# Optimization experiments

Hardware: AMD Instinct MI355X
Metric: run time of the kernel (lower is better)

## Reference

```python
"""Hybrid bidirectional encoder layer: parallel differential-attention and Fourier-mixing branches merged by per-channel sigmoid gates, followed by a squared-ReLU MLP.

Inputs:  x_prompt (BATCH, SEQ, D_MODEL), x_sample (DEC_BATCH, DEC_SEQ, D_MODEL), per-layer weights stacked on a leading DEPTH axis.
Outputs: (y_prompt (BATCH, SEQ, D_MODEL), y_sample (DEC_BATCH, DEC_SEQ, D_MODEL)).
"""
import math
import jax, jax.numpy as jnp
from jax import lax

D_MODEL = 1024
BATCH = 16
SEQ = 2048
DEPTH = 1
DEC_BATCH = 8
DEC_SEQ = 2048

N_HEADS = 8
HEAD_DIM = 64
V_HEAD_DIM = 2 * HEAD_DIM
QK_WIDTH = 2 * N_HEADS * HEAD_DIM
V_WIDTH = N_HEADS * V_HEAD_DIM
N_FOURIER_GROUPS = 4
FOURIER_GROUP = 128
FOURIER_WIDTH = N_FOURIER_GROUPS * FOURIER_GROUP
IN_WIDTH = 2 * QK_WIDTH + V_WIDTH + FOURIER_WIDTH
N_BRANCHES = 2
D_FF = 4 * D_MODEL
ROPE_THETA = 10000.0
Q_BLOCK = 128
EPS = 1e-6
LAMBDA_STD = 0.1


def rmsnorm(x, g):
    xf = x.astype(jnp.float32)
    y = xf * lax.rsqrt(jnp.mean(xf * xf, axis=-1, keepdims=True) + EPS)
    return (y * g.astype(jnp.float32)).astype(x.dtype)


def rope(x):
    S, Dh = x.shape[2], x.shape[3]
    half = Dh // 2
    freqs = ROPE_THETA ** (-jnp.arange(half, dtype=jnp.float32) * 2.0 / Dh)
    ang = jnp.arange(S, dtype=jnp.float32)[:, None] * freqs[None, :]
    cos, sin = jnp.cos(ang), jnp.sin(ang)
    xf = x.astype(jnp.float32)
    x1, x2 = xf[..., :half], xf[..., half:]
    out = jnp.concatenate([x1 * cos - x2 * sin, x2 * cos + x1 * sin], axis=-1)
    return out.astype(x.dtype)


def diff_attention(q, k, v, lam):
    B, H2, S, Dh = q.shape
    nb = S // Q_BLOCK
    qb = q.reshape(B, H2, nb, Q_BLOCK, Dh).transpose(2, 0, 1, 3, 4)
    scale = Dh ** -0.5

    def block(qblk):
        s = jnp.einsum('bhqd,bhkd->bhqk', qblk, k, preferred_element_type=jnp.float32) * scale
        p = jax.nn.softmax(s, axis=-1).reshape(B, N_HEADS, 2, Q_BLOCK, S)
        a = p[:, :, 0] - lam * p[:, :, 1]
        return jnp.einsum('bhqk,bhkd->bhqd', a.astype(v.dtype), v)

    o = lax.map(block, qb)
    return o.transpose(1, 2, 0, 3, 4).reshape(B, N_HEADS, S, V_HEAD_DIM)


def encoder_layer(x, lambda_init, g_mix, w_in, g_q, g_k, lam_q1, lam_k1, lam_q2, lam_k2,
                  g_sub, w_attn_br, w_four_br, w_gate, b_gate, w_out, g_mlp, w_up, w_down):
    B, S, _ = x.shape
    h = rmsnorm(x, g_mix)
    proj = h @ w_in
    q, k, v, f = jnp.split(proj, [QK_WIDTH, 2 * QK_WIDTH, 2 * QK_WIDTH + V_WIDTH], axis=-1)

    q = rmsnorm(q.reshape(B, S, 2 * N_HEADS, HEAD_DIM), g_q).transpose(0, 2, 1, 3)
    k = rmsnorm(k.reshape(B, S, 2 * N_HEADS, HEAD_DIM), g_k).transpose(0, 2, 1, 3)
    q, k = rope(q), rope(k)
    v = v.reshape(B, S, N_HEADS, V_HEAD_DIM).transpose(0, 2, 1, 3)
    lam = (jnp.exp(jnp.sum(lam_q1.astype(jnp.float32) * lam_k1.astype(jnp.float32)))
           - jnp.exp(jnp.sum(lam_q2.astype(jnp.float32) * lam_k2.astype(jnp.float32)))
           + lambda_init)
    o = diff_attention(q, k, v, lam)
    o = rmsnorm(o, g_sub) * (1.0 - lambda_init)
    o = o.transpose(0, 2, 1, 3).reshape(B, S, V_WIDTH)
    attn_out = o @ w_attn_br

    fg = f.reshape(B, S, N_FOURIER_GROUPS, FOURIER_GROUP).astype(jnp.float32)
    fr = jnp.real(jnp.fft.fft2(fg, axes=(1, 3), norm='ortho')).astype(x.dtype)
    four_out = fr.reshape(B, S, FOURIER_WIDTH) @ w_four_br

    gates = jax.nn.sigmoid((h @ w_gate + b_gate).astype(jnp.float32)).astype(x.dtype)
    gates = gates.reshape(B, S, N_BRANCHES, D_MODEL)
    mixed = gates[:, :, 0] * attn_out + gates[:, :, 1] * four_out
    x = x + mixed @ w_out

    h2 = rmsnorm(x, g_mlp)
    u = jnp.square(jax.nn.relu(h2 @ w_up))
    return x + u @ w_down


def setup_inputs(seed: int = 0) -> dict:
    key = jax.random.key(seed)
    ks = jax.random.split(key, 20)
    f32 = jnp.float32

    def nrm(k, shape, scale):
        return jax.random.normal(k, shape, f32) * scale

    def gain(k, shape):
        return 1.0 + 0.02 * jax.random.normal(k, shape, f32)

    L = DEPTH
    return {
        "x_prompt": jax.random.normal(ks[0], (BATCH, SEQ, D_MODEL), f32),
        "x_sample": jax.random.normal(ks[1], (DEC_BATCH, DEC_SEQ, D_MODEL), f32),
        "g_mix": gain(ks[2], (L, D_MODEL)),
        "w_in": nrm(ks[3], (L, D_MODEL, IN_WIDTH), D_MODEL ** -0.5),
        "g_q": gain(ks[4], (L, HEAD_DIM)),
        "g_k": gain(ks[5], (L, HEAD_DIM)),
        "lam_q1": nrm(ks[6], (L, HEAD_DIM), LAMBDA_STD),
        "lam_k1": nrm(ks[7], (L, HEAD_DIM), LAMBDA_STD),
        "lam_q2": nrm(ks[8], (L, HEAD_DIM), LAMBDA_STD),
        "lam_k2": nrm(ks[9], (L, HEAD_DIM), LAMBDA_STD),
        "g_sub": gain(ks[10], (L, V_HEAD_DIM)),
        "w_attn_br": nrm(ks[11], (L, V_WIDTH, D_MODEL), V_WIDTH ** -0.5),
        "w_four_br": nrm(ks[12], (L, FOURIER_WIDTH, D_MODEL), FOURIER_WIDTH ** -0.5),
        "w_gate": nrm(ks[13], (L, D_MODEL, N_BRANCHES * D_MODEL), D_MODEL ** -0.5),
        "b_gate": nrm(ks[14], (L, N_BRANCHES * D_MODEL), 0.02),
        "w_out": nrm(ks[15], (L, D_MODEL, D_MODEL), D_MODEL ** -0.5),
        "g_mlp": gain(ks[16], (L, D_MODEL)),
        "w_up": nrm(ks[17], (L, D_MODEL, D_FF), D_MODEL ** -0.5),
        "w_down": nrm(ks[18], (L, D_FF, D_MODEL), D_FF ** -0.5),
    }


def reference(x_prompt, x_sample, g_mix, w_in, g_q, g_k, lam_q1, lam_k1, lam_q2, lam_k2,
              g_sub, w_attn_br, w_four_br, w_gate, b_gate, w_out, g_mlp, w_up, w_down):
    yp, ys = x_prompt, x_sample
    for l in range(DEPTH):
        lambda_init = 0.8 - 0.6 * math.exp(-0.3 * l)
        params = (g_mix[l], w_in[l], g_q[l], g_k[l], lam_q1[l], lam_k1[l], lam_q2[l], lam_k2[l],
                  g_sub[l], w_attn_br[l], w_four_br[l], w_gate[l], b_gate[l], w_out[l],
                  g_mlp[l], w_up[l], w_down[l])
        yp = encoder_layer(yp, lambda_init, *params)
        ys = encoder_layer(ys, lambda_init, *params)
    return (yp, ys)
```

## Files before the change

kernel.hip:

```cpp
#include <hip/hip_runtime.h>
#include <hip/hip_cooperative_groups.h>
#include <hip/hip_bf16.h>
#include <cstdio>
#include <cstdint>
namespace cg = cooperative_groups;

#ifndef MK_N_LAUNCHES
#define MK_N_LAUNCHES 1
#endif

#ifndef REP_P0
#define REP_P0 1
#endif
#ifndef REP_P1A
#define REP_P1A 1
#endif
#ifndef REP_P1B
#define REP_P1B 1
#endif
#ifndef REP_DFT
#define REP_DFT 1
#endif
#ifndef REP_P3
#define REP_P3 1
// ... 15 lines not shown

constexpr int DM = 1024, SEQ = 2048, NBATCH = 24, NB_PROMPT = 16, M = NBATCH * SEQ;
constexpr int NH = 8, HD = 64, FF = 4096, FW = 512;
constexpr int N1 = 5120;
constexpr float EPS = 1e-6f;
constexpr float LAMBDA_INIT = 0.2f;
constexpr float C2 = 0.125f * 1.4426950408889634f;

constexpr size_t MiB = 1u << 20;
constexpr size_t WS_CTL = 0;
constexpr size_t WS_SSQ = 1 * MiB;
constexpr size_t WS_WUP = 2 * MiB, WS_WDN = 10 * MiB;
constexpr size_t WS_XB = 18 * MiB;
constexpr size_t WS_QO = 114 * MiB;
constexpr size_t WS_K = 210 * MiB;
constexpr size_t WS_V = 306 * MiB;
constexpr size_t WS_FT = 402 * MiB;
constexpr size_t WS_W1 = 450 * MiB;
constexpr size_t WS_DFT = 461 * MiB;
constexpr size_t WS_WMIX = 477 * MiB;
constexpr size_t WS_WOUT = 481 * MiB;
constexpr size_t WS_ROPE = 483 * MiB;
constexpr size_t WS_U = 114 * MiB;
constexpr size_t WS_END = 498 * MiB;

constexpr int RING_BYTES = 131072;
constexpr int LDS_BYTES = 147456;

namespace pg8 {
constexpr int BM = 256, BK = 64, HALF = 128, HTB = HALF * BK * 2, NXCD = 8, WGM = 8;
__host__ __device__ __forceinline__ int lds_byte(int r, int c) { const int st = (r >> 4) * 2 + (c >> 5), rr = r & 15, cc = c & 31, ob = rr * 64 + cc * 2; return st * 1024 + (ob ^ (((ob >> 9) & 1) << 5)); }
__host__ __device__ __forceinline__ void stage_rc(int b, int& R, int& C) { const int st = b / 1024, sb = b % 1024, swz = sb ^ (((sb >> 9) & 1) << 5); R = (st >> 1) * 16 + swz / 64; C = (st & 1) * 32 + (swz % 64) / 2; }
__host__ __device__ __forceinline__ int perm32(int rho) { const int n = rho >> 4, i = rho & 15; return 8 * (i >> 2) + 4 * n + (i & 3); }

struct Unit { int pm, pn, pb; };
struct Gemm { const bf16_t* A; const bf16_t* Bt; int lda, ldb, K; size_t bsA, bsB; const bf16_t* A2; int ksplit; int hB, tB, adiv; const bf16_t* Bt2 = nullptr; };

struct StaticOrder {
    int nM, nN, nwg, G, c;
    __device__ void init(int nM_, int nN_, int nB_, int G_, int c_) { nM = nM_; nN = nN_; nwg = nM_ * nN_ * nB_; G = G_; c = c_; }
    __device__ bool next(int i, Unit& u) const {
        const long L = (long)i * G + c; if (L >= nwg) return false;
        int wgid = (int)L; { const int q = nwg / NXCD, r = nwg % NXCD, xcd = wgid % NXCD, off = wgid / NXCD; wgid = (xcd < r ? xcd * (q + 1) : r * (q + 1) + (xcd - r) * q) + off; }
        const int per = nM * nN; u.pb = wgid / per; const int id = wgid % per;
        const int nig = WGM * nN, gid = id / nig, fm = gid * WGM, gsz = (nM - fm) < WGM ? (nM - fm) : WGM;
        u.pm = fm + ((id % nig) % gsz); u.pn = (id % nig) / gsz; return true;
    }
// ... 13 lines not shown
template <class Epi, bool ALIGN_EPI, bool SPLITA>
__device__ __forceinline__ void gemm_phase(LAS unsigned char* lds, const Gemm g, const StaticOrder& S, const Epi& E) {
    int tid = threadIdx.x; asm volatile("" : "+v"(tid));
    const int wid = __builtin_amdgcn_readfirstlane(tid >> 6), lane = tid & 63, wr = wid >> 2, wc = wid & 3, fr = lane & 15, fq = lane >> 4;
    const int K = g.K, nt = K / BK;
    unsigned voffA[2], voffB[2];
#pragma unroll
    for (int i = 0; i < 2; ++i) { int R, C; stage_rc(tid * 16 + i * 8192, R, C); const int Rb = (R & ~31) + perm32(R & 31);
        voffA[i] = (unsigned)(R * g.lda + C) * 2u; voffB[i] = (unsigned)(Rb * g.ldb + C) * 2u; }
    const size_t kstep = (size_t)(BK * 2);
    const size_t hstepA = (size_t)HALF * g.lda * 2, hstepB = (size_t)g.hB * g.ldb * 2;
    const size_t tstepA = 2 * hstepA, tstepB = (size_t)g.tB * g.ldb * 2;
    [[maybe_unused]] unsigned voffAm[2] = {0u, 0u};
    if constexpr (SPLITA) {
#pragma unroll
        for (int i = 0; i < 2; ++i) { int R, C; stage_rc(tid * 16 + i * 8192, R, C); voffAm[i] = (unsigned)((HALF - 1 - R) * g.lda + C) * 2u; }
    }
    auto kofs = [&](int t) -> size_t { if constexpr (Epi::KBLK) return (size_t)(t >> 2) * (BM * BM * 2) + (size_t)(t & 3) * kstep; else return (size_t)t * kstep; };
    auto mirrored = [&](const Unit& u) -> bool { return SPLITA && (u.pm & 4) != 0; };
    auto baseA1 = [&](const Unit& u) -> const char* {
        if (SPLITA && (u.pm & 4)) return (const char*)g.A + ((size_t)(u.pm & ~7) * BM + (size_t)(2048 - BM * (u.pm & 7) - (HALF - 1))) * g.lda * 2;
        if constexpr (Epi::KBLK) return (const char*)g.A + (size_t)u.pm * ((size_t)BM * g.K * 2);
        return (const char*)g.A + (size_t)u.pm * tstepA + (size_t)(u.pb / g.adiv) * g.bsA * 2; };
    auto baseB = [&](const Unit& u) -> const char* { return (const char*)g.Bt + (size_t)u.pn * tstepB + (size_t)u.pb * g.bsB * 2; };
    const unsigned ldsw = (unsigned)wid * 1024u;
    const int aoff = lds_byte(wr * 64 + fr, fq * 8), boff = lds_byte(wc * 32 + fr, fq * 8);
#define PG8_SA(b, h) (((b) * 2 + (h)) * HTB)
#define PG8_SB(b, h) ((4 + (b) * 2 + (h)) * HTB)
#define PG8_STAGE(bufoff, gbase, voff) do { _Pragma("unroll") for (int _i = 0; _i < 2; ++_i) \
        __builtin_amdgcn_global_load_lds((const unsigned*)((const char*)(gbase) + (voff)[_i]), (LAS unsigned*)(lds + (bufoff) + ldsw + _i * 8192), 16, 0, 0); } while (0)
#define PG8_LDA(dst, b, h) do { _Pragma("unroll") for (int m = 0; m < 4; ++m) _Pragma("unroll") for (int k = 0; k < 2; ++k) dst[m][k] = *(const LAS bf16x8*)(lds + PG8_SA(b, h) + aoff + m * 2048 + k * 1024); } while (0)
#define PG8_LDB(dst, b, h) do { _Pragma("unroll") for (int n = 0; n < 2; ++n) _Pragma("unroll") for (int k = 0; k < 2; ++k) dst[n][k] = *(const LAS bf16x8*)(lds + PG8_SB(b, h) + boff + n * 2048 + k * 1024); } while (0)
#define PG8_MMA(ai, bj, At, Bt) do { __builtin_amdgcn_s_setprio(1); _Pragma("unroll") for (int m = 0; m < 4; ++m) _Pragma("unroll") for (int n = 0; n < 2; ++n) _Pragma("unroll") for (int k = 0; k < 2; ++k) \
        acc[ai][bj][m][n] = __builtin_amdgcn_mfma_f32_16x16x32_bf16(Bt[n][k], At[m][k], acc[ai][bj][m][n], 0, 0, 0); __builtin_amdgcn_s_setprio(0); } while (0)
#define PG8_WAIT_V(n) asm volatile("s_waitcnt vmcnt(" #n ")" ::: "memory")
#define PG8_WAIT_L(n) asm volatile("s_waitcnt lgkmcnt(" #n ")" ::: "memory")
#define PG8_BAR __builtin_amdgcn_s_barrier()
#define PG8_SCHED __builtin_amdgcn_sched_barrier(0)
    Unit cur, nxt; int ui = 0;
    if (!S.next(0, cur)) return;
    Acc acc;
#pragma unroll
    for (int a = 0; a < 2; ++a)
#pragma unroll
        for (int b = 0; b < 2; ++b)
#pragma unroll
            for (int m = 0; m < 4; ++m)
#pragma unroll
                for (int n = 0; n < 2; ++n) acc[a][b][m][n] = (f32x4){0.f, 0.f, 0.f, 0.f};
    bf16x8 At[4][2], B0[2][2], B1[2][2];
    const char* cA = baseA1(cur); const char* cB = baseB(cur);
    const char* cA2 = SPLITA ? (const char*)g.A2 + (size_t)cur.pm * tstepA : cA;
    bool mirC = mirrored(cur);
    { const unsigned vo[2] = {mirC ? voffAm[0] : voffA[0], mirC ? voffAm[1] : voffA[1]}; const char* cAh = mirC ? cA - hstepA : cA + hstepA;
      PG8_STAGE(PG8_SB(0, 0), cB, voffB); PG8_STAGE(PG8_SB(0, 1), cB + hstepB, voffB); PG8_STAGE(PG8_SA(0, 0), cA, vo); PG8_STAGE(PG8_SA(0, 1), cAh, vo);
      if (wr == 1) PG8_BAR;
      PG8_WAIT_V(2); PG8_BAR;
      PG8_STAGE(PG8_SB(1, 0), cB + kstep, voffB); PG8_STAGE(PG8_SA(1, 0), cA + kofs(1), vo); PG8_STAGE(PG8_SB(1, 1), cB + hstepB + kstep, voffB); }
    PG8_WAIT_V(6); PG8_BAR;
    for (;;) {
        const bool has_next = S.next(ui + 1, nxt);
        const char* nA = has_next ? baseA1(nxt) : cA;
        const char* nB = has_next ? baseB(nxt) : cB;
        const bool mirN = has_next ? mirrored(nxt) : mirC;
        for (int t = 0; t < nt; t += 2) {
            const bool last = (t == nt - 2);
            if constexpr (SPLITA) {
                if (mirC && t == (g.ksplit >> 1)) {
#pragma unroll
                    for (int a = 0; a < 2; ++a)
#pragma unroll
                        for (int b = 0; b < 2; ++b)
#pragma unroll
                            for (int m = 0; m < 4; ++m)
#pragma unroll
                                for (int n = 0; n < 2; ++n) acc[a][b][m][n] = -acc[a][b][m][n]; } }
            if constexpr (Epi::MIDK) { if (t == g.ksplit) E.mid(acc, cur, wr, wc, fr, fq, mirC ? -1.0f : 1.0f); }
            const char *a1, *a2;
            if constexpr (SPLITA) {
                a1 = (t + 1 < g.ksplit) ? cA + (size_t)(t + 1) * kstep : cA2 + (size_t)(t + 1 - g.ksplit) * kstep;
                a2 = last ? nA : ((t + 2 < g.ksplit) ? cA + (size_t)(t + 2) * kstep : cA2 + (size_t)(t + 2 - g.ksplit) * kstep);
            } else { a1 = cA + kofs(t + 1); a2 = last ? nA : cA + kofs(t + 2); }
            const char* b2 = last ? nB : cB + (size_t)(t + 2) * kstep;
            const char* a3 = a2 + kstep; const char* b3 = b2 + kstep;
            const bool m1 = SPLITA && mirC && (t + 1 < g.ksplit), m2 = SPLITA && (last ? mirN : (mirC && (t + 2 < g.ksplit)));
            const unsigned vo1[2] = {m1 ? voffAm[0] : voffA[0], m1 ? voffAm[1] : voffA[1]}, vo2[2] = {m2 ? voffAm[0] : voffA[0], m2 ? voffAm[1] : voffA[1]};
            const char* a1h = m1 ? a1 - hstepA : a1 + hstepA; const char* a2h = m2 ? a2 - hstepA : a2 + hstepA;
            PG8_LDB(B0, 0, 0); PG8_LDB(B1, 0, 1); PG8_SCHED; PG8_LDA(At, 0, 0); PG8_STAGE(PG8_SA(1, 1), a1h, vo1);
            PG8_WAIT_V(8); PG8_WAIT_L(0); PG8_BAR; PG8_MMA(0, 0, At, B0); PG8_MMA(0, 1, At, B1); PG8_BAR; PG8_SCHED;
            PG8_LDA(At, 0, 1); PG8_STAGE(PG8_SB(0, 0), b2, voffB); PG8_STAGE(PG8_SB(0, 1), b2 + hstepB, voffB); PG8_STAGE(PG8_SA(0, 0), a2, vo2);
            PG8_WAIT_V(8); PG8_WAIT_L(0); PG8_BAR; PG8_MMA(1, 0, At, B0); PG8_MMA(1, 1, At, B1); PG8_BAR; PG8_SCHED;
            PG8_LDB(B0, 1, 0); PG8_LDB(B1, 1, 1); PG8_SCHED; PG8_LDA(At, 1, 0); PG8_STAGE(PG8_SA(0, 1), a2h, vo2);
            PG8_WAIT_V(8); PG8_WAIT_L(0); PG8_BAR; PG8_MMA(0, 0, At, B0); PG8_MMA(0, 1, At, B1); PG8_BAR; PG8_SCHED;
            PG8_LDA(At, 1, 1); PG8_STAGE(PG8_SB(1, 0), b3, voffB); PG8_STAGE(PG8_SB(1, 1), b3 + hstepB, voffB); PG8_STAGE(PG8_SA(1, 0), a3, vo2);
            PG8_WAIT_V(8); PG8_WAIT_L(0); PG8_BAR; PG8_MMA(1, 0, At, B0); PG8_MMA(1, 1, At, B1); PG8_BAR; PG8_SCHED;
        }
        if constexpr (ALIGN_EPI) { if (wr == 0) PG8_BAR; }
        E(acc, cur, wr, wc, fr, fq);
        if (!has_next) break;
#pragma unroll
        for (int a = 0; a < 2; ++a)
#pragma unroll
            for (int b = 0; b < 2; ++b)
#pragma unroll
                for (int m = 0; m < 4; ++m)
#pragma unroll
                    for (int n = 0; n < 2; ++n) acc[a][b][m][n] = (f32x4){0.f, 0.f, 0.f, 0.f};
        cur = nxt; cA = nA; cB = nB; mirC = mirN; if constexpr (SPLITA) cA2 = (const char*)g.A2 + (size_t)cur.pm * tstepA; ++ui;
        if constexpr (ALIGN_EPI) { if (wr == 1) PG8_BAR; }
    }
    PG8_WAIT_V(0);
    if constexpr (!ALIGN_EPI) { if (wr == 0) PG8_BAR; }
    PG8_BAR;
#undef PG8_SA
#undef PG8_SB
#undef PG8_STAGE
#undef PG8_LDA
#undef PG8_LDB
#undef PG8_MMA
#undef PG8_WAIT_V
#undef PG8_WAIT_L
#undef PG8_BAR
#undef PG8_SCHED
}

struct EpiFT {
    static constexpr bool KBLK = false; static constexpr bool MIDK = false;
    bf16_t* O;
    __device__ __forceinline__ void mid(Acc&, const Unit&, int, int, int, int) const {}
    __device__ __forceinline__ void operator()(const Acc& acc, const Unit& u, int wr, int wc, int fr, int fq) const {
        const int row0 = u.pm * BM + wr * 64 + fr, col0 = u.pb * 1024 + u.pn * 128 + wc * 32 + 8 * fq;
#pragma unroll
        for (int ai = 0; ai < 2; ++ai)
#pragma unroll
            for (int m = 0; m < 4; ++m) { bf16_t* rowp = O + (size_t)(row0 + ai * HALF + m * 16) * M + col0;
                *(u32x4*)(rowp) = pack8(acc[ai][0][m][0] + acc[ai][1][m][0], acc[ai][0][m][1] + acc[ai][1][m][1]);
                *(u32x4*)(rowp + NBATCH * 1024) = pack8(acc[ai][0][m][0] - acc[ai][1][m][0], acc[ai][0][m][1] - acc[ai][1][m][1]); }
    }
};
struct EpiDft {
    static constexpr bool KBLK = false; static constexpr bool MIDK = false;
    bf16_t* O;
    __device__ __forceinline__ void mid(Acc&, const Unit&, int, int, int, int) const {}
    __device__ __forceinline__ void operator()(const Acc& acc, const Unit& u, int wr, int wc, int fr, int fq) const {
        const int parity = u.pb / NBATCH, batch = u.pb - parity * NBATCH;
        const int r0 = u.pm * BM + wr * 64 + fr, col0 = u.pn * BM + wc * 32 + 8 * fq;
        bf16_t* base0 = O + (size_t)batch * SEQ * DM + col0;
#pragma unroll
        for (int ai = 0; ai < 2; ++ai)
#pragma unroll
            for (int m = 0; m < 4; ++m) { const int r = r0 + ai * HALF + m * 16, pq = r >> 9, k = 2 * (r & 511) + parity;
                bf16_t* base = base0 + pq * 512;
#pragma unroll
                for (int bj = 0; bj < 2; ++bj) { const u32x4 w = pack8(acc[ai][bj][m][0], acc[ai][bj][m][1]);
                    if (k != 0) { *(u32x4*)(base + (size_t)k * DM + bj * HALF) = w; }
                    else if (pq == 0) { *(u32x4*)(base + bj * HALF) = w; }
                    else { *(u32x4*)(base - 512 + (size_t)1024 * DM + bj * HALF) = w;
                           const u32x4 z = {0u, 0u, 0u, 0u}; *(u32x4*)(base + bj * HALF) = z; *(u32x4*)(base + (size_t)1024 * DM + bj * HALF) = z; } } }
    }
};
struct EpiG1 {
    static constexpr bool KBLK = false; static constexpr bool MIDK = false;
    bf16_t *QO, *KB, *VB, *G0; const float *ropec, *ropes; const LAS float* cst;
    __device__ __forceinline__ void mid(Acc&, const Unit&, int, int, int, int) const {}
    __device__ __forceinline__ void operator()(const Acc& acc, const Unit& u, int wr, int wc, int fr, int fq) const {
        const int row0 = u.pm * BM + wr * 64 + fr; const int pn = u.pn;
        if (pn < 8) {
            const bool isq = pn < 4; const int hm = 4 * (pn & 3) + wc; bf16_t* dst = (isq ? QO : KB) + hm * 64 + 8 * fq; const LAS float* g = cst + 2048 + (isq ? 0 : 64) + 8 * fq;
            const float sc = isq ? C2 : 1.0f;
            const f32x4 gl0 = *(const LAS f32x4*)(g), gl1 = *(const LAS f32x4*)(g + 4), gh0 = *(const LAS f32x4*)(g + 32), gh1 = *(const LAS f32x4*)(g + 36);
            const f32x4 k0 = *(const LAS f32x4*)(cst + 2176 + 8 * fq), k1 = *(const LAS f32x4*)(cst + 2176 + 8 * fq + 4);
            const f32x4 t0 = *(const LAS f32x4*)(cst + 2208 + 8 * fq), t1 = *(const LAS f32x4*)(cst + 2208 + 8 * fq + 4);
#pragma unroll
            for (int ai = 0; ai < 2; ++ai) {
                const int sb = (row0 + ai * HALF) & (SEQ - 1);
                f32x4 c0 = *(const f32x4*)(ropec + sb * 32 + 8 * fq), c1 = *(const f32x4*)(ropec + sb * 32 + 8 * fq + 4);
                f32x4 s0 = *(const f32x4*)(ropes + sb * 32 + 8 * fq), s1 = *(const f32x4*)(ropes + sb * 32 + 8 * fq + 4);
#pragma unroll
                for (int m = 0; m < 4; ++m) {
                    const int row = row0 + ai * HALF + m * 16;
                    if (m > 0) { const f32x4 nc0 = c0 * k0 - s0 * t0, ns0 = s0 * k0 + c0 * t0, nc1 = c1 * k1 - s1 * t1, ns1 = s1 * k1 + c1 * t1; c0 = nc0; s0 = ns0; c1 = nc1; s1 = ns1; }
                    const f32x4 a0 = acc[ai][0][m][0], a1 = acc[ai][0][m][1], b0 = acc[ai][1][m][0], b1 = acc[ai][1][m][1];
                    f32x4 q2 = a0 * a0 + a1 * a1 + b0 * b0 + b1 * b1; float ss = (q2[0] + q2[1]) + (q2[2] + q2[3]);
                    ss = quad_sum(ss);
                    const float rinv = __builtin_amdgcn_rsqf(ss * (1.0f / 64.0f) + EPS) * sc;
// ... 17 lines not shown
            const f32x4 ba0 = *(const LAS f32x4*)(cst + col0), ba1 = *(const LAS f32x4*)(cst + col0 + 4), bb0 = *(const LAS f32x4*)(cst + 1024 + col0), bb1 = *(const LAS f32x4*)(cst + 1024 + col0 + 4);
            const float NL2E = -1.4426950408889634f;
#pragma unroll
            for (int ai = 0; ai < 2; ++ai)
#pragma unroll
                for (int m = 0; m < 4; ++m) {
                    const int grow = row0 + ai * HALF + m * 16;
                    const size_t off = (size_t)(grow >> 8) * (BM * DM) + (size_t)(col0 >> 7) * (BM * 128) + (size_t)(grow & (BM - 1)) * 128 + (col0 & 127);
                    f32x4 z0[2] = {acc[ai][0][m][0] + ba0, acc[ai][0][m][1] + ba1}, z1[2] = {acc[ai][1][m][0] + bb0, acc[ai][1][m][1] + bb1};
                    u32x4 w = {0u, 0u, 0u, 0u}; const float C255 = 1.0f / 255.0f;
#pragma unroll
                    for (int n = 0; n < 2; ++n)
#pragma unroll
                        for (int e = 0; e < 4; ++e) {
                            const float e0 = __builtin_amdgcn_exp2f(fminf(z0[n][e] * NL2E, 40.f)), e1 = __builtin_amdgcn_exp2f(fminf(z1[n][e] * NL2E, 40.f));
                            const float q0 = fmaxf(__builtin_amdgcn_rcpf(__builtin_fmaf(e0, C255, C255)) + 0.5f, 1.0f), q1 = __builtin_amdgcn_rcpf(__builtin_fmaf(e1, C255, C255)) + 0.5f;
                            w[n] = __builtin_amdgcn_cvt_pk_u8_f32(q0, (unsigned)e, w[n]); w[2 + n] = __builtin_amdgcn_cvt_pk_u8_f32(q1, (unsigned)e, w[2 + n]); }
                    *(u32x4*)(G0 + off) = w;
                }
        }
    }
};
struct EpiMix {
    static constexpr bool KBLK = false; static constexpr bool MIDK = true;
    const bf16_t* G0; bf16_t* O;
    template <int MODE> __device__ __forceinline__ void scale(Acc& acc, const Unit& u, int wr, int wc, int fr, int fq, float sg = 1.0f) const {
        int row0 = u.pm * BM + wr * 64 + fr; const int col0 = u.pn * BM + wc * 32 + 8 * fq;
        asm volatile("" : "+v"(row0));
        u32x4 gv[2][4][2];
#pragma unroll
        for (int ai = 0; ai < 2; ++ai)
#pragma unroll
            for (int m = 0; m < 4; ++m)
#pragma unroll
                for (int bj = 0; bj < 2; ++bj) { const int grow = row0 + ai * HALF + m * 16, gcol = col0 + bj * HALF;
                    const bf16_t* gp = G0 + (size_t)(grow >> 8) * (BM * DM) + (size_t)(gcol >> 7) * (BM * 128) + (size_t)(grow & (BM - 1)) * 128 + (gcol & 127);
                    if (MODE == 0) gv[ai][m][bj] = *(const u32x4*)gp;
                    else { const u32x2 h = *(const u32x2*)gp; gv[ai][m][bj] = (u32x4){h.x, h.y, 0u, 0u}; } }
        asm volatile("" ::: "memory");
#pragma unroll
        for (int ai = 0; ai < 2; ++ai)
#pragma unroll
            for (int m = 0; m < 4; ++m)
#pragma unroll
                for (int bj = 0; bj < 2; ++bj)
#pragma unroll
                    for (int n = 0; n < 2; ++n)
#pragma unroll
                        for (int e = 0; e < 4; ++e) { const float q0 = (float)((gv[ai][m][bj][n] >> (8 * e)) & 255u);
                            if (MODE == 0) { const float q1 = (float)((gv[ai][m][bj][2 + n] >> (8 * e)) & 255u); acc[ai][bj][m][n][e] *= (q1 * sg) * __builtin_amdgcn_rcpf(q0); }
                            else acc[ai][bj][m][n][e] *= q0 * (1.0f / 255.0f); }
        asm volatile("" ::: "memory");
    }
    __device__ __forceinline__ void mid(Acc& acc, const Unit& u, int wr, int wc, int fr, int fq, float sg) const { scale<0>(acc, u, wr, wc, fr, fq, sg); }
    __device__ __forceinline__ void operator()(Acc& acc, const Unit& u, int wr, int wc, int fr, int fq) const {
        scale<1>(acc, u, wr, wc, fr, fq);
        const int row0 = u.pm * BM + wr * 64 + fr, col0 = u.pn * BM + wc * 32 + 8 * fq;
#pragma unroll
        for (int ai = 0; ai < 2; ++ai)
#pragma unroll
            for (int m = 0; m < 4; ++m) { bf16_t* rowp = O + (size_t)u.pm * (BM * DM) + (size_t)u.pn * (BM * BM) + (size_t)((row0 + ai * HALF + m * 16) & (BM - 1)) * BM + (col0 & (BM - 1));
#pragma unroll
                for (int bj = 0; bj < 2; ++bj) *(u32x4*)(rowp + bj * HALF) = pack8(acc[ai][bj][m][0], acc[ai][bj][m][1]); }
    }
};
struct EpiOut {
    static constexpr bool KBLK = true;  static constexpr bool MIDK = false;
    const float* xn; bf16_t* X1B; float* ssq;
    __device__ __forceinline__ void mid(Acc&, const Unit&, int, int, int, int) const {}
    __device__ __forceinline__ void operator()(const Acc& acc, const Unit& u, int wr, int wc, int fr, int fq) const {
        const int row0 = u.pm * BM + wr * 64 + fr, col0 = u.pn * BM + wc * 32 + 8 * fq;
#pragma unroll
        for (int ai = 0; ai < 2; ++ai) {
            u32x4 xw[4][2]; float nr[4];
#pragma unroll
            for (int m = 0; m < 4; ++m) { nr[m] = xn[row0 + ai * HALF + m * 16];
#pragma unroll
                for (int bj = 0; bj < 2; ++bj) xw[m][bj] = *(const u32x4*)(X1B + (size_t)(row0 + ai * HALF + m * 16) * DM + col0 + bj * HALF); }
#pragma unroll
            for (int m = 0; m < 4; ++m) {
                const int row = row0 + ai * HALF + m * 16; const size_t off = (size_t)row * DM + col0; float ss = 0.f;
#pragma unroll
                for (int bj = 0; bj < 2; ++bj) {
                    f32x4 xa, xb2; unpack8(xw[m][bj], xa, xb2);
                    const f32x4 v0 = xa * nr[m] + acc[ai][bj][m][0], v1 = xb2 * nr[m] + acc[ai][bj][m][1];
                    *(u32x4*)(X1B + off + bj * HALF) = pack8(v0, v1);
                    const f32x4 q = v0 * v0 + v1 * v1; ss += (q[0] + q[1]) + (q[2] + q[3]); }
                ss = quad_sum(ss);
                if (fq == 0) atomicAdd(ssq + row, ss);
            }
            asm volatile("" ::: "memory");
        }
    }
};
struct EpiUp {
    static constexpr bool KBLK = false; static constexpr bool MIDK = false;
    const float* ssq; bf16_t* U;
    __device__ __forceinline__ void mid(Acc&, const Unit&, int, int, int, int) const {}
    __device__ __forceinline__ void operator()(const Acc& acc, const Unit& u, int wr, int wc, int fr, int fq) const {
        const int row0 = u.pm * BM + wr * 64 + fr, col0 = u.pn * BM + wc * 32 + 8 * fq;
#pragma unroll
        for (int ai = 0; ai < 2; ++ai)
#pragma unroll
            for (int m = 0; m < 4; ++m) {
                const int row = row0 + ai * HALF + m * 16; const float rinv = __builtin_amdgcn_rsqf(ssq[row] * (1.0f / DM) + EPS);
                bf16_t* rowp = U + (size_t)u.pm * (BM * FF) + (size_t)u.pn * (BM * BM) + (size_t)(row & (BM - 1)) * BM + (col0 & (BM - 1));
#pragma unroll
                for (int bj = 0; bj < 2; ++bj) { f32x4 v0 = acc[ai][bj][m][0] * rinv, v1 = acc[ai][bj][m][1] * rinv;
#pragma unroll
                    for (int e = 0; e < 4; ++e) { const float a = fmaxf(v0[e], 0.f), b = fmaxf(v1[e], 0.f); v0[e] = a * a; v1[e] = b * b; }
                    *(u32x4*)(rowp + bj * HALF) = pack8(v0, v1); }
            }
    }
};
struct EpiDown {
    static constexpr bool KBLK = true; static constexpr bool MIDK = false;
    float* out; const bf16_t* X1B;
    __device__ __forceinline__ void mid(Acc&, const Unit&, int, int, int, int) const {}
    __device__ __forceinline__ void operator()(const Acc& acc, const Unit& u, int wr, int wc, int fr, int fq) const {
        const int row0 = u.pm * BM + wr * 64 + fr, col0 = u.pn * BM + wc * 32 + 8 * fq;
#pragma unroll
        for (int ai = 0; ai < 2; ++ai) {
            u32x4 xv[4][2];
#pragma unroll
            for (int m = 0; m < 4; ++m)
#pragma unroll
                for (int bj = 0; bj < 2; ++bj) xv[m][bj] = *(const u32x4*)(X1B + (size_t)(row0 + ai * HALF + m * 16) * DM + col0 + bj * HALF);
#pragma unroll
            for (int m = 0; m < 4; ++m)
#pragma unroll
                for (int bj = 0; bj < 2; ++bj) { float* rowp = out + (size_t)(row0 + ai * HALF + m * 16) * DM + col0 + bj * HALF; f32x4 a, b; unpack8(xv[m][bj], a, b);
                    *(f32x4*)(rowp) = a + acc[ai][bj][m][0]; *(f32x4*)(rowp + 4) = b + acc[ai][bj][m][1]; }
            asm volatile("" ::: "memory");
        }
    }
};
}

namespace att {
// ... 314 lines not shown
        __builtin_amdgcn_fence(__ATOMIC_ACQUIRE, "agent");
        asm volatile("s_waitcnt vmcnt(0)" ::: "memory");
    }
    __syncthreads();
}

struct Args { const float* in[19]; float* out; unsigned char* ws; int ph_lo, ph_hi; };

__global__ void __launch_bounds__(512, 2) fwd_kernel(Args args) {
    extern __shared__ __attribute__((aligned(16))) unsigned char lds_raw[];
    LAS unsigned char* lds = (LAS unsigned char*)lds_raw;
    const int tid = threadIdx.x, lane = tid & 63, wave = __builtin_amdgcn_readfirstlane(tid >> 6);
    const int G = gridDim.x, bx = blockIdx.x;
    const int vcu = (G % 8 == 0) ? (bx % 8) * (G / 8) + bx / 8 : bx;
    unsigned char* ws = args.ws;
    const float* x_p = args.in[0]; const float* x_s = args.in[1]; const float* g_mix = args.in[2]; const float* w_in = args.in[3]; const float* g_q = args.in[4]; const float* g_k = args.in[5];
    const float* lam_q1 = args.in[6]; const float* lam_k1 = args.in[7]; const float* lam_q2 = args.in[8]; const float* lam_k2 = args.in[9]; const float* g_sub = args.in[10];
    const float* w_attn = args.in[11]; const float* w_four = args.in[12]; const float* w_gate = args.in[13]; const float* b_gate = args.in[14]; const float* w_out = args.in[15];
    const float* g_mlp = args.in[16]; const float* w_up = args.in[17]; const float* w_down = args.in[18];
    float* out = args.out;
    float* SSQ = (float*)(ws + WS_SSQ);
    bf16_t* WUP = (bf16_t*)(ws + WS_WUP); bf16_t* WDN = (bf16_t*)(ws + WS_WDN); bf16_t* XB = (bf16_t*)(ws + WS_XB); bf16_t* QO = (bf16_t*)(ws + WS_QO);
    bf16_t* KB = (bf16_t*)(ws + WS_K); bf16_t* VB = (bf16_t*)(ws + WS_V); bf16_t* FT = (bf16_t*)(ws + WS_FT); bf16_t* W1 = (bf16_t*)(ws + WS_W1); bf16_t* DFT = (bf16_t*)(ws + WS_DFT);
    bf16_t* WMIX = (bf16_t*)(ws + WS_WMIX); bf16_t* WOUT = (bf16_t*)(ws + WS_WOUT); float* ROPEC = (float*)(ws + WS_ROPE); float* ROPES = ROPEC + SEQ * 32; bf16_t* UB = (bf16_t*)(ws + WS_U);
    bf16_t* G0 = (bf16_t*)out;
    bf16_t* MIXED = KB; bf16_t* PQ = (bf16_t*)out + (size_t)M * DM; bf16_t* X1B = XB;
    float* XN = (float*)(ws + WS_SSQ + 256 * 1024);

    const int lo = args.ph_lo, hi = args.ph_hi;
#define IN(k) (lo <= (k) && (k) < hi)
    unsigned* BARW = (unsigned*)(ws + WS_CTL);
    volatile LAS unsigned* MISC = (volatile LAS unsigned*)(lds + LDS_BYTES - 64);
    if (tid < 16) MISC[tid] = 0u;
    __syncthreads();
    XcdBarrier xbar = xcd_barrier_post(BARW, MISC);
#if MK_N_LAUNCHES == 1
#define SEAM(k) do { if (IN(k) && IN((k) + 1)) xcd_barrier(xbar); } while (0)
#else
#define SEAM(k) do { } while (0)
#endif

    if (IN(0)) for (int rep_ = 0; rep_ < REP_P0; ++rep_) {
        LAS float* scr = (LAS float*)(lds + wave * 16384);
        LAS float* tab = (LAS float*)(lds + 8 * 16384);
        if (tid < 128) { tab[tid] = cospif((float)tid * (1.0f / 64.0f)); tab[128 + tid] = sinpif((float)tid * (1.0f / 64.0f)); }
        __syncthreads();
        const bool wrole = wave >= 4;
// ... 54 lines not shown
          LAS float* cst = (LAS float*)(lds + RING_BYTES);
          for (int i = tid; i < 2240; i += 512) cst[i] = (i < 2048) ? b_gate[i] : (i < 2112) ? g_q[i - 2048] : (i < 2176) ? g_k[i - 2112] : (i < 2208) ? ROPEC[16 * 32 + i - 2176] : ROPES[16 * 32 + i - 2208];
          __syncthreads();
          pg8::EpiG1 E{QO, KB, VB, G0, ROPEC, ROPES, cst};
          pg8::gemm_phase<pg8::EpiG1, true, false>(lds, g, S, E); }
        xcd_split_arrive(BARW + 4096, xbar);
        for (int rep_ = 0; rep_ < REP_P1B; ++rep_)
        { pg8::Gemm g{W1 + (size_t)N1 * DM, XB, DM, DM, DM, 0, (size_t)SEQ * DM, nullptr, 0, 1024, 128, 1 << 30}; pg8::StaticOrder S; S.init(FW / 256, 8, NBATCH, G, bx);
          pg8::EpiFT E{FT};
          pg8::gemm_phase<pg8::EpiFT, true, false>(lds, g, S, E); }
        xcd_split_arrive(BARW + 8192, xbar);
    }

    if (IN(2)) {
        {
            LAS float* scr = (LAS float*)(lds + wave * 16384);
            LAS float* tab = (LAS float*)(lds + 8 * 16384);
            if (tid < 128) { tab[tid] = cospif((float)tid * (1.0f / 64.0f)); tab[128 + tid] = sinpif((float)tid * (1.0f / 64.0f)); }
            __syncthreads();
            const int gw8 = vcu * 8 + wave, NGW8 = G * 8;
            constexpr int IE = 512, IF = 512, IG = 2048, IH = 2048, NLATE = IE + IF + IG + IH;
            for (int it = gw8; it < NLATE; it += NGW8) {
                int r = it;
                if (r < IE) { const int rb = r >> 4, kb = r & 15; p0_transpose_item(w_attn, 1024, 32 * rb, 64 * kb, g_sub, 127, 1.0f - LAMBDA_INIT, WMIX, 32 * rb, 2048, 1024, scr, lane); continue; } r -= IE;
                if (r < IF) { const int rb = r >> 4, kb = r & 15; p0_transpose_item(w_out, 1024, 32 * rb, 64 * kb, nullptr, 0, 1.f, WOUT, 32 * rb, DM, 0, scr, lane); continue; } r -= IF;
                if (r < IG) { const int rb = r >> 4, kb = r & 15; p0_transpose_item(w_up, 4096, 32 * rb, 64 * kb, g_mlp, 1023, 1.f, WUP, 32 * rb, DM, 0, scr, lane); continue; } r -= IG;
                { const int rb = r >> 6, kb = r & 63; p0_transpose_item(w_down, 1024, 32 * rb, 64 * kb, nullptr, 0, 1.f, WDN, 32 * rb, FF, 0, scr, lane); }
            }
            for (int it = gw8; it < 1024; it += NGW8) {
                const int pq = it >> 9, gg = (it >> 7) & 3, cb = (it >> 5) & 3, nb = it & 31, r32 = lane & 31, hi = lane >> 5;
                const LAS float* T = tab + pq * 128; const int c = 32 * cb + r32;
                float bv[64];
#pragma unroll
                for (int t = 0; t < 64; ++t) bv[t] = w_four[(size_t)(gg * 128 + 2 * t + hi) * DM + 32 * nb + r32];
                f32x16 acc = f32x16{};
#pragma unroll
                for (int t = 0; t < 64; ++t) acc = __builtin_amdgcn_mfma_f32_32x32x2f32(T[(c * (2 * t + hi)) & 127], bv[t], acc, 0, 0, 0);
                const float sgn = pq ? -(1.0f / 512.0f) : (1.0f / 512.0f);
                bf16_t* orow = WMIX + (size_t)(32 * nb + r32) * 2048 + pq * 512 + gg * 128 + 32 * cb + 4 * hi;
#pragma unroll
                for (int q = 0; q < 4; ++q) { u32x2 w; w.x = pg8::cvt_pk_bf16(acc[4 * q] * sgn, acc[4 * q + 1] * sgn); w.y = pg8::cvt_pk_bf16(acc[4 * q + 2] * sgn, acc[4 * q + 3] * sgn); *(u32x2*)(orow + 8 * q) = w; }
            }
            __syncthreads();
        }
        xcd_split_wait(BARW + 4096, xbar);
        const float s1 = wave_sum(lam_q1[lane] * lam_k1[lane]), s2 = wave_sum(lam_q2[lane] * lam_k2[lane]);
        const float lam = __expf(s1) - __expf(s2) + LAMBDA_INIT;
        for (int i = 0; ; ++i) { const int L = i * G + vcu, NU = NBATCH * NH * (SEQ / 256); if (L >= NU) break;
            const int bh = L >> 3, qb = L & 7, Ln = L + G, nbh = Ln >> 3;
            att::attn_unit(bh >> 3, bh & 7, qb, i == 0, Ln < NU, nbh >> 3, nbh & 7, QO, KB, VB, lam, (char*)lds_raw); }
        __syncthreads();
        xcd_split_wait(BARW + 8192, xbar);
        for (int rep_ = 0; rep_ < REP_DFT; ++rep_)
        { pg8::Gemm g{DFT, FT, 1024, M, 1024, (size_t)1024 * 1024, 1024, nullptr, 0, 128, 256, NBATCH}; pg8::StaticOrder S; S.init(1024 / 256, FW / 256, 2 * NBATCH, G, (bx + G / 2) % G);
          pg8::EpiDft E{PQ};
          pg8::gemm_phase<pg8::EpiDft, true, false>(lds, g, S, E); }
    }
    SEAM(2);

    if (IN(3)) for (int rep_ = 0; rep_ < REP_P3; ++rep_) {
        pg8::Gemm g{PQ, WMIX, DM, 2048, 2048, 0, 0, QO, 16, 128, 256, 1}; pg8::StaticOrder S; S.init(M / 256, DM / 256, 1, G, bx);
        pg8::EpiMix E{G0, MIXED};
        pg8::gemm_phase<pg8::EpiMix, true, true>(lds, g, S, E);
    }
    SEAM(3);

    if (IN(4)) {
        pg8::Gemm g{MIXED, WOUT, 256, DM, DM, 0, 0, nullptr, 0, 128, 256, 1}; pg8::StaticOrder S; S.init(M / 256, DM / 256, 1, G, bx);
        pg8::EpiOut E{XN, X1B, SSQ};
        pg8::gemm_phase<pg8::EpiOut, true, false>(lds, g, S, E);
    }
    SEAM(4);

    if (IN(5)) for (int rep_ = 0; rep_ < REP_P5; ++rep_) {
        pg8::Gemm g{X1B, WUP, DM, DM, DM, 0, 0, nullptr, 0, 128, 256, 1}; pg8::StaticOrder S; S.init(M / 256, FF / 256, 1, G, bx);
        pg8::EpiUp E{SSQ, UB};
        pg8::gemm_phase<pg8::EpiUp, true, false>(lds, g, S, E);
    }
    SEAM(5);

    if (IN(6)) {
        pg8::Gemm g{UB, WDN, 256, FF, FF, 0, 0, nullptr, 0, 128, 256, 1}; pg8::StaticOrder S; S.init(M / 256, DM / 256, 1, G, bx);
        pg8::EpiDown E{out, X1B};
        pg8::gemm_phase<pg8::EpiDown, true, false>(lds, g, S, E);
    }
#undef IN
#undef SEAM
}

extern "C" void kernel_launch(void* const* d_in, const int* in_sizes, int n_in, void* d_out, int out_size, void* d_ws, size_t ws_size, hipStream_t stream) {
    static int grid = 0;
    if (grid == 0) {
        if (n_in != 19 || out_size != M * DM || ws_size < WS_END) { fprintf(stderr, "kernel_launch: unexpected shapes (n_in %d, out %d, ws %zu)\n", n_in, out_size, ws_size); grid = -1; return; }
        int dev = 0, cus = 0, per_cu = 0;
        if (hipGetDevice(&dev) != hipSuccess || hipDeviceGetAttribute(&cus, hipDeviceAttributeMultiprocessorCount, dev) != hipSuccess) { grid = -1; return; }
        if (hipFuncSetAttribute((const void*)fwd_kernel, hipFuncAttributeMaxDynamicSharedMemorySize, LDS_BYTES) != hipSuccess) { fprintf(stderr, "kernel_launch: hipFuncSetAttribute failed\n"); grid = -1; return; }
        if (hipOccupancyMaxActiveBlocksPerMultiprocessor(&per_cu, (const void*)fwd_kernel, 512, LDS_BYTES) != hipSuccess || per_cu < 1) { fprintf(stderr, "kernel_launch: occupancy query says %d\n", per_cu); per_cu = 1; }
        (void)hipGetLastError();
        grid = cus;
        if (grid % 8 != 0) grid -= grid % 8;
    }
    if (grid < 0) return;
    if (hipMemsetAsync((char*)d_ws + WS_CTL, 0, 65536, stream) != hipSuccess) { fprintf(stderr, "kernel_launch: memset of the barrier words failed\n"); return; }
    Args a{};
    for (int i = 0; i < 19; ++i) a.in[i] = (const float*)d_in[i];
// ... 11 lines not shown
```

Baseline: 2.273 ms.

## Pre-negate mirrored mix weights and block-tile the down-projection weight layout

Builds a second copy of the mix weight matrix, with the Fourier-imaginary half sign-flipped, so mirrored tiles of the split-A GEMM read from it. This removes the in-loop accumulator negation and the sign argument of the mid-K scaling step. The down-projection weight is also stored in 256x256 blocked tiles (KBLKB), so its B operand is read from contiguous 256-row blocks, matching the blocked A operand. The cost is an extra 4 MiB of workspace and doubled transpose/write work during weight preparation.

Result: no change. 2.259 ms (median of 3 runs) (-0.6%).

```diff
diff --git a/kernel.hip b/kernel.hip
--- a/kernel.hip
+++ b/kernel.hip
@@ -61,7 +61,8 @@
 constexpr size_t WS_WOUT = 481 * MiB;
 constexpr size_t WS_ROPE = 483 * MiB;
 constexpr size_t WS_U = 114 * MiB;
-constexpr size_t WS_END = 498 * MiB;
+constexpr size_t WS_WMIX2 = 498 * MiB;
+constexpr size_t WS_END = 502 * MiB;
 
 constexpr int RING_BYTES = 131072;
 constexpr int LDS_BYTES = 147456;
@@ -121,7 +122,10 @@
         if (SPLITA && (u.pm & 4)) return (const char*)g.A + ((size_t)(u.pm & ~7) * BM + (size_t)(2048 - BM * (u.pm & 7) - (HALF - 1))) * g.lda * 2;
         if constexpr (Epi::KBLK) return (const char*)g.A + (size_t)u.pm * ((size_t)BM * g.K * 2);
         return (const char*)g.A + (size_t)u.pm * tstepA + (size_t)(u.pb / g.adiv) * g.bsA * 2; };
-    auto baseB = [&](const Unit& u) -> const char* { return (const char*)g.Bt + (size_t)u.pn * tstepB + (size_t)u.pb * g.bsB * 2; };
+    auto kofsB = [&](int t) -> size_t { if constexpr (Epi::KBLKB) return (size_t)(t >> 2) * (BM * BM * 2) + (size_t)(t & 3) * kstep; else return (size_t)t * kstep; };
+    auto baseB = [&](const Unit& u) -> const char* {
+        if constexpr (Epi::KBLKB) return (const char*)g.Bt + (size_t)u.pn * ((size_t)BM * g.K * 2);
+        return (const char*)((SPLITA && (u.pm & 4)) ? g.Bt2 : g.Bt) + (size_t)u.pn * tstepB + (size_t)u.pb * g.bsB * 2; };
     const unsigned ldsw = (unsigned)wid * 1024u;
     const int aoff = lds_byte(wr * 64 + fr, fq * 8), boff = lds_byte(wc * 32 + fr, fq * 8);
 #define PG8_SA(b, h) (((b) * 2 + (h)) * HTB)
@@ -164,23 +168,13 @@
         const bool mirN = has_next ? mirrored(nxt) : mirC;
         for (int t = 0; t < nt; t += 2) {
             const bool last = (t == nt - 2);
-            if constexpr (SPLITA) {
-                if (mirC && t == (g.ksplit >> 1)) {
-#pragma unroll
-                    for (int a = 0; a < 2; ++a)
-#pragma unroll
-                        for (int b = 0; b < 2; ++b)
-#pragma unroll
-                            for (int m = 0; m < 4; ++m)
-#pragma unroll
-                                for (int n = 0; n < 2; ++n) acc[a][b][m][n] = -acc[a][b][m][n]; } }
-            if constexpr (Epi::MIDK) { if (t == g.ksplit) E.mid(acc, cur, wr, wc, fr, fq, mirC ? -1.0f : 1.0f); }
+            if constexpr (Epi::MIDK) { if (t == g.ksplit) E.mid(acc, cur, wr, wc, fr, fq); }
             const char *a1, *a2;
             if constexpr (SPLITA) {
                 a1 = (t + 1 < g.ksplit) ? cA + (size_t)(t + 1) * kstep : cA2 + (size_t)(t + 1 - g.ksplit) * kstep;
                 a2 = last ? nA : ((t + 2 < g.ksplit) ? cA + (size_t)(t + 2) * kstep : cA2 + (size_t)(t + 2 - g.ksplit) * kstep);
             } else { a1 = cA + kofs(t + 1); a2 = last ? nA : cA + kofs(t + 2); }
-            const char* b2 = last ? nB : cB + (size_t)(t + 2) * kstep;
+            const char* b2 = last ? nB : cB + kofsB(t + 2);
             const char* a3 = a2 + kstep; const char* b3 = b2 + kstep;
             const bool m1 = SPLITA && mirC && (t + 1 < g.ksplit), m2 = SPLITA && (last ? mirN : (mirC && (t + 2 < g.ksplit)));
             const unsigned vo1[2] = {m1 ? voffAm[0] : voffA[0], m1 ? voffAm[1] : voffA[1]}, vo2[2] = {m2 ? voffAm[0] : voffA[0], m2 ? voffAm[1] : voffA[1]};
@@ -224,7 +218,7 @@
 }
 
 struct EpiFT {
-    static constexpr bool KBLK = false; static constexpr bool MIDK = false;
+    static constexpr bool KBLKB = false; static constexpr bool KBLK = false; static constexpr bool MIDK = false;
     bf16_t* O;
     __device__ __forceinline__ void mid(Acc&, const Unit&, int, int, int, int) const {}
     __device__ __forceinline__ void operator()(const Acc& acc, const Unit& u, int wr, int wc, int fr, int fq) const {
@@ -238,7 +232,7 @@
     }
 };
 struct EpiDft {
-    static constexpr bool KBLK = false; static constexpr bool MIDK = false;
+    static constexpr bool KBLKB = false; static constexpr bool KBLK = false; static constexpr bool MIDK = false;
     bf16_t* O;
     __device__ __forceinline__ void mid(Acc&, const Unit&, int, int, int, int) const {}
     __device__ __forceinline__ void operator()(const Acc& acc, const Unit& u, int wr, int wc, int fr, int fq) const {
@@ -259,7 +253,7 @@
     }
 };
 struct EpiG1 {
-    static constexpr bool KBLK = false; static constexpr bool MIDK = false;
+    static constexpr bool KBLKB = false; static constexpr bool KBLK = false; static constexpr bool MIDK = false;
     bf16_t *QO, *KB, *VB, *G0; const float *ropec, *ropes; const LAS float* cst;
     __device__ __forceinline__ void mid(Acc&, const Unit&, int, int, int, int) const {}
     __device__ __forceinline__ void operator()(const Acc& acc, const Unit& u, int wr, int wc, int fr, int fq) const {
@@ -323,9 +317,9 @@
     }
 };
 struct EpiMix {
-    static constexpr bool KBLK = false; static constexpr bool MIDK = true;
+    static constexpr bool KBLKB = false; static constexpr bool KBLK = false; static constexpr bool MIDK = true;
     const bf16_t* G0; bf16_t* O;
-    template <int MODE> __device__ __forceinline__ void scale(Acc& acc, const Unit& u, int wr, int wc, int fr, int fq, float sg = 1.0f) const {
+    template <int MODE> __device__ __forceinline__ void scale(Acc& acc, const Unit& u, int wr, int wc, int fr, int fq) const {
         int row0 = u.pm * BM + wr * 64 + fr; const int col0 = u.pn * BM + wc * 32 + 8 * fq;
         asm volatile("" : "+v"(row0));
         u32x4 gv[2][4][2];
@@ -349,11 +343,11 @@
                     for (int n = 0; n < 2; ++n)
 #pragma unroll
                         for (int e = 0; e < 4; ++e) { const float q0 = (float)((gv[ai][m][bj][n] >> (8 * e)) & 255u);
-                            if (MODE == 0) { const float q1 = (float)((gv[ai][m][bj][2 + n] >> (8 * e)) & 255u); acc[ai][bj][m][n][e] *= (q1 * sg) * __builtin_amdgcn_rcpf(q0); }
+                            if (MODE == 0) { const float q1 = (float)((gv[ai][m][bj][2 + n] >> (8 * e)) & 255u); acc[ai][bj][m][n][e] *= q1 * __builtin_amdgcn_rcpf(q0); }
                             else acc[ai][bj][m][n][e] *= q0 * (1.0f / 255.0f); }
         asm volatile("" ::: "memory");
     }
-    __device__ __forceinline__ void mid(Acc& acc, const Unit& u, int wr, int wc, int fr, int fq, float sg) const { scale<0>(acc, u, wr, wc, fr, fq, sg); }
+    __device__ __forceinline__ void mid(Acc& acc, const Unit& u, int wr, int wc, int fr, int fq) const { scale<0>(acc, u, wr, wc, fr, fq); }
     __device__ __forceinline__ void operator()(Acc& acc, const Unit& u, int wr, int wc, int fr, int fq) const {
         scale<1>(acc, u, wr, wc, fr, fq);
         const int row0 = u.pm * BM + wr * 64 + fr, col0 = u.pn * BM + wc * 32 + 8 * fq;
@@ -366,7 +360,7 @@
     }
 };
 struct EpiOut {
-    static constexpr bool KBLK = true;  static constexpr bool MIDK = false;
+    static constexpr bool KBLKB = false; static constexpr bool KBLK = true;  static constexpr bool MIDK = false;
     const float* xn; bf16_t* X1B; float* ssq;
     __device__ __forceinline__ void mid(Acc&, const Unit&, int, int, int, int) const {}
     __device__ __forceinline__ void operator()(const Acc& acc, const Unit& u, int wr, int wc, int fr, int fq) const {
@@ -395,7 +389,7 @@
     }
 };
 struct EpiUp {
-    static constexpr bool KBLK = false; static constexpr bool MIDK = false;
+    static constexpr bool KBLKB = false; static constexpr bool KBLK = false; static constexpr bool MIDK = false;
     const float* ssq; bf16_t* U;
     __device__ __forceinline__ void mid(Acc&, const Unit&, int, int, int, int) const {}
     __device__ __forceinline__ void operator()(const Acc& acc, const Unit& u, int wr, int wc, int fr, int fq) const {
@@ -415,7 +409,7 @@
     }
 };
 struct EpiDown {
-    static constexpr bool KBLK = true; static constexpr bool MIDK = false;
+    static constexpr bool KBLKB = true; static constexpr bool KBLK = true; static constexpr bool MIDK = false;
     float* out; const bf16_t* X1B;
     __device__ __forceinline__ void mid(Acc&, const Unit&, int, int, int, int) const {}
     __device__ __forceinline__ void operator()(const Acc& acc, const Unit& u, int wr, int wc, int fr, int fq) const {
@@ -776,7 +770,7 @@
     float* SSQ = (float*)(ws + WS_SSQ);
     bf16_t* WUP = (bf16_t*)(ws + WS_WUP); bf16_t* WDN = (bf16_t*)(ws + WS_WDN); bf16_t* XB = (bf16_t*)(ws + WS_XB); bf16_t* QO = (bf16_t*)(ws + WS_QO);
     bf16_t* KB = (bf16_t*)(ws + WS_K); bf16_t* VB = (bf16_t*)(ws + WS_V); bf16_t* FT = (bf16_t*)(ws + WS_FT); bf16_t* W1 = (bf16_t*)(ws + WS_W1); bf16_t* DFT = (bf16_t*)(ws + WS_DFT);
-    bf16_t* WMIX = (bf16_t*)(ws + WS_WMIX); bf16_t* WOUT = (bf16_t*)(ws + WS_WOUT); float* ROPEC = (float*)(ws + WS_ROPE); float* ROPES = ROPEC + SEQ * 32; bf16_t* UB = (bf16_t*)(ws + WS_U);
+    bf16_t* WMIX = (bf16_t*)(ws + WS_WMIX); bf16_t* WMIX2 = (bf16_t*)(ws + WS_WMIX2); bf16_t* WOUT = (bf16_t*)(ws + WS_WOUT); float* ROPEC = (float*)(ws + WS_ROPE); float* ROPES = ROPEC + SEQ * 32; bf16_t* UB = (bf16_t*)(ws + WS_U);
     bf16_t* G0 = (bf16_t*)out;
     bf16_t* MIXED = KB; bf16_t* PQ = (bf16_t*)out + (size_t)M * DM; bf16_t* X1B = XB;
     float* XN = (float*)(ws + WS_SSQ + 256 * 1024);
@@ -877,10 +871,12 @@
             constexpr int IE = 512, IF = 512, IG = 2048, IH = 2048, NLATE = IE + IF + IG + IH;
             for (int it = gw8; it < NLATE; it += NGW8) {
                 int r = it;
-                if (r < IE) { const int rb = r >> 4, kb = r & 15; p0_transpose_item(w_attn, 1024, 32 * rb, 64 * kb, g_sub, 127, 1.0f - LAMBDA_INIT, WMIX, 32 * rb, 2048, 1024, scr, lane); continue; } r -= IE;
+                if (r < IE) { const int rb = r >> 4, kb = r & 15; p0_transpose_item(w_attn, 1024, 32 * rb, 64 * kb, g_sub, 127, 1.0f - LAMBDA_INIT, WMIX, 32 * rb, 2048, 1024, scr, lane);
+                              p0_transpose_item(w_attn, 1024, 32 * rb, 64 * kb, g_sub, 127, 1.0f - LAMBDA_INIT, WMIX2, 32 * rb, 2048, 1024, scr, lane); continue; } r -= IE;
                 if (r < IF) { const int rb = r >> 4, kb = r & 15; p0_transpose_item(w_out, 1024, 32 * rb, 64 * kb, nullptr, 0, 1.f, WOUT, 32 * rb, DM, 0, scr, lane); continue; } r -= IF;
                 if (r < IG) { const int rb = r >> 4, kb = r & 15; p0_transpose_item(w_up, 4096, 32 * rb, 64 * kb, g_mlp, 1023, 1.f, WUP, 32 * rb, DM, 0, scr, lane); continue; } r -= IG;
-                { const int rb = r >> 6, kb = r & 63; p0_transpose_item(w_down, 1024, 32 * rb, 64 * kb, nullptr, 0, 1.f, WDN, 32 * rb, FF, 0, scr, lane); }
+                { const int rb = r >> 6, kb = r & 63, drow = 32 * rb, k0 = 64 * kb;
+                  p0_transpose_item(w_down, 1024, drow, k0, nullptr, 0, 1.f, WDN + (size_t)(drow >> 8) * (256 * FF) + (size_t)(k0 >> 8) * (256 * 256), drow & 255, 256, (k0 & 255) - k0, scr, lane); }
             }
             for (int it = gw8; it < 1024; it += NGW8) {
                 const int pq = it >> 9, gg = (it >> 7) & 3, cb = (it >> 5) & 3, nb = it & 31, r32 = lane & 31, hi = lane >> 5;
@@ -893,8 +889,10 @@
                 for (int t = 0; t < 64; ++t) acc = __builtin_amdgcn_mfma_f32_32x32x2f32(T[(c * (2 * t + hi)) & 127], bv[t], acc, 0, 0, 0);
                 const float sgn = pq ? -(1.0f / 512.0f) : (1.0f / 512.0f);
                 bf16_t* orow = WMIX + (size_t)(32 * nb + r32) * 2048 + pq * 512 + gg * 128 + 32 * cb + 4 * hi;
-#pragma unroll
-                for (int q = 0; q < 4; ++q) { u32x2 w; w.x = pg8::cvt_pk_bf16(acc[4 * q] * sgn, acc[4 * q + 1] * sgn); w.y = pg8::cvt_pk_bf16(acc[4 * q + 2] * sgn, acc[4 * q + 3] * sgn); *(u32x2*)(orow + 8 * q) = w; }
+                bf16_t* orow2 = WMIX2 + (orow - WMIX); const unsigned flip = pq ? 0x80008000u : 0u;
+#pragma unroll
+                for (int q = 0; q < 4; ++q) { u32x2 w; w.x = pg8::cvt_pk_bf16(acc[4 * q] * sgn, acc[4 * q + 1] * sgn); w.y = pg8::cvt_pk_bf16(acc[4 * q + 2] * sgn, acc[4 * q + 3] * sgn); *(u32x2*)(orow + 8 * q) = w;
+                    w.x ^= flip; w.y ^= flip; *(u32x2*)(orow2 + 8 * q) = w; }
             }
             __syncthreads();
         }
@@ -914,7 +912,7 @@
     SEAM(2);
 
     if (IN(3)) for (int rep_ = 0; rep_ < REP_P3; ++rep_) {
-        pg8::Gemm g{PQ, WMIX, DM, 2048, 2048, 0, 0, QO, 16, 128, 256, 1}; pg8::StaticOrder S; S.init(M / 256, DM / 256, 1, G, bx);
+        pg8::Gemm g{PQ, WMIX, DM, 2048, 2048, 0, 0, QO, 16, 128, 256, 1, WMIX2}; pg8::StaticOrder S; S.init(M / 256, DM / 256, 1, G, bx);
         pg8::EpiMix E{G0, MIXED};
         pg8::gemm_phase<pg8::EpiMix, true, true>(lds, g, S, E);
     }
@@ -935,7 +933,7 @@
     SEAM(5);
 
     if (IN(6)) {
-        pg8::Gemm g{UB, WDN, 256, FF, FF, 0, 0, nullptr, 0, 128, 256, 1}; pg8::StaticOrder S; S.init(M / 256, DM / 256, 1, G, bx);
+        pg8::Gemm g{UB, WDN, 256, 256, FF, 0, 0, nullptr, 0, 128, 256, 1}; pg8::StaticOrder S; S.init(M / 256, DM / 256, 1, G, bx);
         pg8::EpiDown E{out, X1B};
         pg8::gemm_phase<pg8::EpiDown, true, false>(lds, g, S, E);
     }
```
